# Optimization experiments

Measured on AMD Instinct MI355X. Metric: run time of the kernel, lower is better.

Reference implementation:

```python
import math
import jax
import jax.numpy as jnp
from jax import lax
import numpy as np

D_MODEL = 1024
BATCH = 16
SEQ = 2048
DEPTH = 2
DEC_BATCH = 2
DEC_SEQ = 16384

BRANCH_W = 512
N_BRANCH = 3
HY_W = BRANCH_W
HY_ORDER = 2
HY_SHORT = 3
HY_EMB = 33
HY_FILTER_HIDDEN = 64
HY_FAST_PCT = 0.3
HY_SLOW_PCT = 1.5
HY_TARGET = 1e-2
MLA_HEADS = 4
MLA_NOPE = 128
MLA_ROPE = 64
MLA_V = 128
MLA_Q_LORA = 256
MLA_KV_LORA = 128
ROPE_THETA = 10000.0
Q_BLOCK = 128
GDN_HEADS = 4
GDN_DK = 128
GDN_DV = 128
GDN_CONV = 3
GDN_CHUNK = 64
D_FF = -(-8 * D_MODEL // (3 * 256)) * 256
NORM_EPS = 1e-6

IN_SIZES = (
    (HY_ORDER + 1) * HY_W,
    MLA_Q_LORA,
    MLA_KV_LORA + MLA_ROPE,
    GDN_HEADS * (2 * GDN_DK + GDN_DV),
    GDN_HEADS * GDN_DV,
    2 * GDN_HEADS,
    2 * GDN_HEADS,
    N_BRANCH * D_MODEL,
)
D_IN = sum(IN_SIZES)


def rms_norm(x, g):
    xf = x.astype(jnp.float32)
    y = xf * lax.rsqrt(jnp.mean(xf * xf, axis=-1, keepdims=True) + NORM_EPS)
    return (y * g.astype(jnp.float32)).astype(x.dtype)


def centred_dwconv(x, w):
    k = w.shape[0]
    p = k // 2
    L = x.shape[1]
    xp = jnp.pad(x, ((0, 0), (p, p), (0, 0)))
    out = xp[:, 0:L] * w[0]
    for i in range(1, k):
        out = out + xp[:, i:i + L] * w[i]
    return out


def hyena_filter_bank(L, w1, b1, freq, w2, b2, w3):
    f32 = jnp.float32
    t = jnp.linspace(0.0, 1.0, L, dtype=f32)[:, None]
    bands = (HY_EMB - 1) // 2
    wpos = (2.0 * math.pi / L) * jnp.arange(L, dtype=f32)[:, None]
    fr = jnp.linspace(1e-4, bands - 1, bands, dtype=f32)[None, :]
    feats = jnp.concatenate([t, jnp.cos(fr * wpos), -jnp.sin(fr * wpos)], axis=-1)
    freq = freq.astype(f32)
    h = jnp.sin(freq * (feats @ w1.astype(f32) + b1.astype(f32)))
    h = jnp.sin(freq * (h @ w2.astype(f32) + b2.astype(f32)))
    h = (h @ w3.astype(f32)).reshape(L, HY_ORDER, 2, HY_W)
    deltas = jnp.abs(jnp.linspace(math.log(HY_TARGET) / HY_SLOW_PCT,
                                  math.log(HY_TARGET) / HY_FAST_PCT, HY_W, dtype=f32))
    h = h * jnp.exp(-t * deltas)[:, None, None, :]
    fwd = h[:, :, 0]
    bwd = h[1:, :, 1][::-1]
    kern = jnp.concatenate([fwd, jnp.zeros((1, HY_ORDER, HY_W), f32), bwd], axis=0)
    kern = kern / jnp.sum(jnp.abs(kern), axis=0, keepdims=True)
    return jnp.fft.rfft(kern, axis=0)


def hyena_mixer(u, conv_w, conv_b, w1, b1, freq, w2, b2, w3, skip):
    L = u.shape[1]
    u = (centred_dwconv(u, conv_w) + conv_b).astype(jnp.float32)
    x1, x2, v = jnp.split(u, 3, axis=-1)
    kf = hyena_filter_bank(L, w1, b1, freq, w2, b2, w3)
    z = v
    for o, gate in enumerate((x1, x2)):
        zf = jnp.fft.rfft(z, n=2 * L, axis=1)
        conv = jnp.fft.irfft(zf * kf[None, :, o], n=2 * L, axis=1)[:, :L]
        z = gate * (conv + skip[o].astype(jnp.float32) * z)
    return z


def rope_tables(L):
    half = MLA_ROPE // 2
    inv = ROPE_THETA ** (-jnp.arange(half, dtype=jnp.float32) / half)
    ang = jnp.arange(L, dtype=jnp.float32)[:, None] * inv[None, :]
    return jnp.cos(ang), jnp.sin(ang)


def apply_rope(x, cos, sin):
    x1, x2 = jnp.split(x, 2, axis=-1)
    return jnp.concatenate([x1 * cos - x2 * sin, x2 * cos + x1 * sin], axis=-1).astype(x.dtype)


def mla_mixer(q_lat, kv_lat, q_norm, wq_b, kv_norm, wkv_b):
    B, L, _ = q_lat.shape
    q = (rms_norm(q_lat, q_norm) @ wq_b).reshape(B, L, MLA_HEADS, MLA_NOPE + MLA_ROPE)
    q_nope, q_pe = q[..., :MLA_NOPE], q[..., MLA_NOPE:]
    c_kv, k_pe = kv_lat[..., :MLA_KV_LORA], kv_lat[..., MLA_KV_LORA:]
    kv = (rms_norm(c_kv, kv_norm) @ wkv_b).reshape(B, L, MLA_HEADS, MLA_NOPE + MLA_V)
    k_nope, v = kv[..., :MLA_NOPE], kv[..., MLA_NOPE:]
    cos, sin = rope_tables(L)
    q_pe = apply_rope(q_pe, cos[:, None, :], sin[:, None, :])
    k_pe = apply_rope(k_pe, cos, sin)
    scale = (MLA_NOPE + MLA_ROPE) ** -0.5
    nblk = L // Q_BLOCK
    qn_b = jnp.moveaxis(q_nope.reshape(B, nblk, Q_BLOCK, MLA_HEADS, MLA_NOPE), 1, 0)
    qp_b = jnp.moveaxis(q_pe.reshape(B, nblk, Q_BLOCK, MLA_HEADS, MLA_ROPE), 1, 0)

    def attend(args):
        qn, qp = args
        s = (jnp.einsum('bqhd,bkhd->bhqk', qn, k_nope)
             + jnp.einsum('bqhr,bkr->bhqk', qp, k_pe))
        p = jax.nn.softmax(s.astype(jnp.float32) * scale, axis=-1).astype(v.dtype)
        return jnp.einsum('bhqk,bkhd->bqhd', p, v)

    o = lax.map(attend, (qn_b, qp_b))
    return jnp.moveaxis(o, 0, 1).reshape(B, L, MLA_HEADS * MLA_V)


def l2_normalise(x):
    return x * lax.rsqrt(jnp.sum(x * x, axis=-1, keepdims=True) + NORM_EPS)


def chunk_gated_delta(q, k, v, g, beta):
    B, L, H, DK = q.shape
    DV = v.shape[-1]
    C = GDN_CHUNK
    N = L // C

    def chunks(t):
        return jnp.swapaxes(t.reshape(B, N, C, H, t.shape[-1]), 2, 3)

    q, k, v = chunks(q), chunks(k), chunks(v)
    g = jnp.swapaxes(g.reshape(B, N, C, H), 2, 3)
    beta = jnp.swapaxes(beta.reshape(B, N, C, H), 2, 3)
    gc = jnp.cumsum(g, axis=-1)
    idx = jnp.arange(C)
    causal = idx[:, None] >= idx[None, :]
    strict = idx[:, None] > idx[None, :]
    decay_mask = jnp.exp(jnp.where(causal, gc[..., :, None] - gc[..., None, :], -jnp.inf))
    kb = k * beta[..., None]
    vb = v * beta[..., None]
    a_strict = jnp.where(strict, jnp.einsum('bnhid,bnhjd->bnhij', kb, k) * decay_mask, 0.0)
    m = a_strict + jnp.eye(C, dtype=q.dtype)
    rhs = jnp.concatenate([vb, kb * jnp.exp(gc)[..., None]], axis=-1)
    sol = lax.linalg.triangular_solve(m, rhs, left_side=True, lower=True, unit_diagonal=True)
    u, w = sol[..., :DV], sol[..., DV:]
    attn_qk = jnp.einsum('bnhid,bnhjd->bnhij', q, k) * decay_mask
    q_dec = q * jnp.exp(gc)[..., None]
    k_dec = k * jnp.exp(gc[..., -1:] - gc)[..., None]
    chunk_decay = jnp.exp(gc[..., -1])

    def step(S, xs):
        w_c, u_c, qd, kd, aqk, dec = xs
        v_new = u_c - jnp.einsum('bhcd,bhde->bhce', w_c, S)
        o = jnp.einsum('bhcd,bhde->bhce', qd, S) + jnp.einsum('bhij,bhje->bhie', aqk, v_new)
        S = S * dec[..., None, None] + jnp.einsum('bhcd,bhce->bhde', kd, v_new)
        return S, o

    xs = tuple(jnp.moveaxis(t, 1, 0) for t in (w, u, q_dec, k_dec, attn_qk, chunk_decay))
    S0 = jnp.zeros((B, H, DK, DV), q.dtype)
    _, o = lax.scan(step, S0, xs)
    return jnp.transpose(o, (1, 0, 3, 2, 4)).reshape(B, L, H, DV)


def gdn_mixer(qkv, z, b_raw, a_raw, conv_w, a_log, dt_bias, out_norm):
    B, L, _ = qkv.shape
    f32 = jnp.float32
    qkv = jax.nn.silu(centred_dwconv(qkv, conv_w).astype(f32))
    nqk = GDN_HEADS * GDN_DK
    q = l2_normalise(qkv[..., :nqk].reshape(B, L, GDN_HEADS, GDN_DK)) * (GDN_DK ** -0.5)
    k = l2_normalise(qkv[..., nqk:2 * nqk].reshape(B, L, GDN_HEADS, GDN_DK))
    v = qkv[..., 2 * nqk:].reshape(B, L, GDN_HEADS, GDN_DV)
    beta = jax.nn.sigmoid(b_raw.astype(f32)).reshape(B, L, 2, GDN_HEADS)
    g = (-jnp.exp(a_log.astype(f32))
         * jax.nn.softplus(a_raw.astype(f32).reshape(B, L, 2, GDN_HEADS) + dt_bias.astype(f32)))
    o_f = chunk_gated_delta(q, k, v, g[:, :, 0], beta[:, :, 0])
    flip = lambda t: jnp.flip(t, axis=1)
    o_b = flip(chunk_gated_delta(flip(q), flip(k), flip(v), flip(g[:, :, 1]), flip(beta[:, :, 1])))
    o = rms_norm(o_f + o_b, out_norm) * jax.nn.silu(z.astype(f32).reshape(B, L, GDN_HEADS, GDN_DV))
    return o.reshape(B, L, GDN_HEADS * GDN_DV)


def trunk_layer(x, norm_mix_pre, norm_mix_post, norm_ffn_pre, norm_ffn_post, w_in,
                hy_conv_w, hy_conv_b, hy_ffn_w1, hy_ffn_b1, hy_sin_freq, hy_ffn_w2, hy_ffn_b2,
                hy_ffn_w3, hy_skip, mla_q_norm, mla_wq_b, mla_kv_norm, mla_wkv_b,
                gdn_conv_w, gdn_a_log, gdn_dt_bias, gdn_out_norm,
                w_branch, w_out, w_gate, w_up, w_down):
    B, L, _ = x.shape
    dt = x.dtype
    h = rms_norm(x, norm_mix_pre)
    proj = h @ w_in
    points = [int(p) for p in np.cumsum(IN_SIZES)[:-1]]
    hy_in, mla_q, mla_kv, gdn_qkv, gdn_z, gdn_b, gdn_a, gate_logits = jnp.split(proj, points, axis=-1)
    o_hy = hyena_mixer(hy_in, hy_conv_w, hy_conv_b, hy_ffn_w1, hy_ffn_b1, hy_sin_freq,
                       hy_ffn_w2, hy_ffn_b2, hy_ffn_w3, hy_skip)
    o_mla = mla_mixer(mla_q, mla_kv, mla_q_norm, mla_wq_b, mla_kv_norm, mla_wkv_b)
    o_gdn = gdn_mixer(gdn_qkv, gdn_z, gdn_b, gdn_a, gdn_conv_w, gdn_a_log, gdn_dt_bias, gdn_out_norm)
    gates = jax.nn.sigmoid(gate_logits.astype(jnp.float32)).astype(dt).reshape(B, L, N_BRANCH, D_MODEL)
    branches = (o_hy, o_mla, o_gdn)
    merged = gates[:, :, 0] * (branches[0].astype(dt) @ w_branch[0])
    for i in range(1, N_BRANCH):
        merged = merged + gates[:, :, i] * (branches[i].astype(dt) @ w_branch[i])
    x = x + rms_norm(merged @ w_out, norm_mix_post)
    h = rms_norm(x, norm_ffn_pre)
    f = (jax.nn.silu(h @ w_gate) * (h @ w_up)) @ w_down
    return x + rms_norm(f, norm_ffn_post)


def setup_inputs(seed: int = 0) -> dict:
    key = jax.random.key(seed)
    ks = iter(jax.random.split(key, 40))
    f32 = jnp.float32

    def nrm(shape, scale):
        return scale * jax.random.normal(next(ks), shape, f32)

    def gain(shape):
        return 1.0 + 0.05 * jax.random.normal(next(ks), shape, f32)

    D = D_MODEL
    x_prompt = nrm((BATCH, SEQ, D), 1.0)
    x_sample = nrm((DEC_BATCH, DEC_SEQ, D), 1.0)
    a_log = jnp.log(jax.random.uniform(next(ks), (DEPTH, 2, GDN_HEADS), f32, 1.0, 16.0))
    dt0 = jnp.exp(jax.random.uniform(next(ks), (DEPTH, 2, GDN_HEADS), f32,
                                     math.log(1e-3), math.log(1e-1)))
    dt_bias = dt0 + jnp.log(-jnp.expm1(-dt0))
    return {
        "x_prompt": x_prompt,
        "x_sample": x_sample,
        "norm_mix_pre": gain((DEPTH, D)),
        "norm_mix_post": gain((DEPTH, D)),
        "norm_ffn_pre": gain((DEPTH, D)),
        "norm_ffn_post": gain((DEPTH, D)),
# ... rest of the reference not shown
```

## Files before the change

kernel.hip:

```cpp
#include <hip/hip_runtime.h>
#include <hip/hip_cooperative_groups.h>
#include <cstdio>
#include <cmath>
namespace cg = cooperative_groups;

typedef unsigned short bf16;
using bf16x8 = __attribute__((ext_vector_type(8))) short;
using f32x4 = __attribute__((ext_vector_type(4))) float;
#define DI __device__ __forceinline__
#define NTHR 512
#define MFMA16(a, b, c) __builtin_amdgcn_mfma_f32_16x16x32_bf16((a), (b), (c), 0, 0, 0)

constexpr int DM = 1024;
constexpr int T = 32768;
constexpr int DFF = 2816;
constexpr int DIN = 7120;
constexpr float EPS = 1e-6f;

constexpr size_t E_WIN = 4224ull * 1024, E_WGT = 3072ull * 1024, E_WQ = 768ull * 256, E_WKV = 1024ull * 128,
                 E_WBR = 3ull * 1024 * 512, E_WOUT = 1024ull * 1024, E_WGU = 5632ull * 1024, E_WDN = 1024ull * 2816;
constexpr size_t EO_WIN = 0, EO_WGT = EO_WIN + E_WIN, EO_WQ = EO_WGT + E_WGT, EO_WKV = EO_WQ + E_WQ, EO_WBR = EO_WKV + E_WKV,
                 EO_WOUT = EO_WBR + E_WBR, EO_WGU = EO_WOUT + E_WOUT, EO_WDN = EO_WGU + E_WGU, E_WL = EO_WDN + E_WDN;
constexpr size_t OFF_W = 0;
constexpr size_t SZ_WL = E_WL * 2;
// ... 28 lines not shown
constexpr size_t SZ_HYSCR_BLK = 4ull * 16384 * 8;
constexpr size_t OFF_F = OFF_B;
constexpr size_t SZ_B = 4 * SZ_T512 + 256 * SZ_HYSCR_BLK;
constexpr size_t OFF_C = OFF_B + SZ_B;
constexpr size_t OFF_Q = OFF_C, OFF_K = OFF_Q + (size_t)T * 768 * 2, OFF_VT = OFF_K + (size_t)T * 768 * 2;
constexpr size_t OFF_D = OFF_VT + SZ_T512;
constexpr size_t OFF_GQ = OFF_D, OFF_GK = OFF_GQ + SZ_T512, OFF_GV = OFF_GK + SZ_T512;
constexpr size_t OFF_OF = OFF_GV;
constexpr size_t OFF_XB = OFF_GV + SZ_T512;
constexpr size_t WS_NEED = OFF_XB + (size_t)T * 1024 * 2;

constexpr size_t DYN_LDS = 152 * 1024;

struct Params {
  const float* in[29];
  float* out;
  char* ws;
};

struct Ctx {
  const float* const* in;
  float* out;
  char* ws;
  char* smem;
  int layer, group, nseq, L, logL;
  const float* xin;
  float* xout;
};

DI int otid() { int t = (int)__builtin_amdgcn_workitem_id_x(); asm volatile("" : "+v"(t)); return t; }
typedef __bf16 nbf16x2 __attribute__((ext_vector_type(2)));
DI bf16 f2bf(float x) { const __bf16 h = (__bf16)x; return __builtin_bit_cast(unsigned short, h); }
DI float bf2f(bf16 b) { return __uint_as_float(((unsigned)b) << 16); }
DI unsigned pack2(float a, float b) { nbf16x2 v; v[0] = (__bf16)a; v[1] = (__bf16)b; return __builtin_bit_cast(unsigned, v); }
DI float lo16(unsigned u) { return __uint_as_float(u << 16); }
DI float hi16(unsigned u) { return __uint_as_float(u & 0xffff0000u); }
DI float sigmoidf_(float x) { return 1.f / (1.f + __expf(-x)); }
DI float siluf_(float x) { return x / (1.f + __expf(-x)); }
DI void unpack8(uint4 v, float* f) {
  f[0] = lo16(v.x); f[1] = hi16(v.x); f[2] = lo16(v.y); f[3] = hi16(v.y);
  f[4] = lo16(v.z); f[5] = hi16(v.z); f[6] = lo16(v.w); f[7] = hi16(v.w);
}
DI uint4 pack8(const float* f) {
  uint4 v; v.x = pack2(f[0], f[1]); v.y = pack2(f[2], f[3]); v.z = pack2(f[4], f[5]); v.w = pack2(f[6], f[7]); return v;
}
DI float cos2pi(float x) { return __builtin_amdgcn_cosf(x); }
DI float sin2pi(float x) { return __builtin_amdgcn_sinf(x); }
DI float fast_sin(float x) { float r = x * 0.15915494309189535f; r -= floorf(r); return sin2pi(r); }

template <class F>
DI void convT(bf16* dst, int N, int K, const float* src, const float* src2, int ld, const float* gain, F cmap, bf16* tile) {
  const int tid = otid();
  const int tilesN = N / 64, tilesK = K / 64;
  for (int it = blockIdx.x; it < tilesN * tilesK; it += gridDim.x) {
    const int tn = it % tilesN, tk = it / tilesN;
    for (int e = tid; e < 4096; e += NTHR) {
      const int kk = e >> 6, nn = e & 63;
      const int k = tk * 64 + kk, n = tn * 64 + nn;
      const int sc = cmap(n);
      float v = 0.f;
      if (sc >= 0) {
        const float* s = (sc & (1 << 28)) ? src2 : src;
        v = s[(size_t)k * ld + (sc & ((1 << 28) - 1))];
        if (gain) v *= gain[k];
      }
      tile[nn * 66 + kk] = f2bf(v);
    }
    __syncthreads();
    for (int e = tid; e < 4096; e += NTHR) {
      const int nn = e >> 6, kk = e & 63;
      dst[(size_t)(tn * 64 + nn) * K + tk * 64 + kk] = tile[nn * 66 + kk];
    }
    __syncthreads();
  }
}

DI void phase_weights(const Ctx& c) {
  bf16* tile = (bf16*)c.smem;
  for (int layer = 0; layer < 2; ++layer) {
    bf16* W = (bf16*)(c.ws + OFF_W + layer * SZ_WL);
    const float* w_in = c.in[6] + (size_t)layer * DM * DIN;
    const float* g_mix = c.in[2] + layer * DM;
    const float* g_ffn = c.in[4] + layer * DM;
    convT(W + EO_WIN, 4224, 1024, w_in, w_in, DIN, g_mix, [](int n) -> int {
      if (n < 1792) return n;
      if (n < 2048) return (n - 1792 < 192) ? n : -1;
      if (n < 3584) return 1984 + (n - 2048);
      if (n < 4096) return 3520 + (n - 3584);
      return (n - 4096 < 16) ? 4032 + (n - 4096) : -1; }, tile);
    convT(W + EO_WGT, 3072, 1024, w_in, w_in, DIN, g_mix, [](int n) -> int { return 4048 + n; }, tile);
    convT(W + EO_WQ, 768, 256, c.in[17] + (size_t)layer * 256 * 768, nullptr, 768, c.in[16] + layer * 256, [](int n) -> int { return n; }, tile);
    convT(W + EO_WKV, 1024, 128, c.in[19] + (size_t)layer * 128 * 1024, nullptr, 1024, c.in[18] + layer * 128, [](int n) -> int { return n; }, tile);
    for (int b = 0; b < 3; ++b)
      convT(W + EO_WBR + (size_t)b * 1024 * 512, 1024, 512, c.in[24] + ((size_t)layer * 3 + b) * 512 * 1024, nullptr, 1024, nullptr, [](int n) -> int { return n; }, tile);
    convT(W + EO_WOUT, 1024, 1024, c.in[25] + (size_t)layer * DM * DM, nullptr, 1024, nullptr, [](int n) -> int { return n; }, tile);
    convT(W + EO_WGU, 5632, 1024, c.in[26] + (size_t)layer * DM * DFF, c.in[27] + (size_t)layer * DM * DFF, DFF, g_ffn, [](int n) -> int {
      const int grp = n >> 5, w = n & 31;
      return (w < 16) ? (grp * 16 + w) : ((grp * 16 + w - 16) | (1 << 28)); }, tile);
    convT(W + EO_WDN, 1024, 2816, c.in[28] + (size_t)layer * DFF * DM, nullptr, 1024, nullptr, [](int n) -> int { return n; }, tile);
  }
}

DI void phase_filter_mlp(const Ctx& c) {
  float* feats = (float*)c.smem;
  float* h1 = feats + 8 * 36;
  const int tid = otid(), nn = tid >> 6, j = tid & 63;
  const int per_layer = 2048 / 8 + 16384 / 8;
  for (int it = blockIdx.x; it < 2 * per_layer; it += gridDim.x) {
    const int layer = it / per_layer; int r = it % per_layer;
    int L, n0; bf16* H2t;
    if (r < 256) { L = 2048; n0 = r * 8; H2t = (bf16*)(c.ws + OFF_H2 + layer * SZ_H2L); }
    else { L = 16384; n0 = (r - 256) * 8; H2t = (bf16*)(c.ws + OFF_H2 + layer * SZ_H2L) + 64 * 2048; }
    const float* w1 = c.in[9] + layer * 33 * 64;
    const float* b1 = c.in[10] + layer * 64;
    const float* fq = c.in[11] + layer * 64;
    const float* w2 = c.in[12] + layer * 64 * 64;
    const float* b2 = c.in[13] + layer * 64;
    const int n = n0 + nn;
    if (j < 33) {
      float f;
      if (j == 0) f = (float)n / (float)(L - 1);
      else {
        const int b = (j - 1) & 15;
        const float fr = 1e-4f + (float)b * ((15.0f - 1e-4f) / 15.0f);
        double rev = (double)fr * (double)n / (double)L;
        const float fr_ = (float)(rev - floor(rev));
        f = (j <= 16) ? cos2pi(fr_) : -sin2pi(fr_);
      }
      feats[nn * 36 + j] = f;
    }
    __syncthreads();
    float a = b1[j];
    for (int f = 0; f < 33; ++f) a += feats[nn * 36 + f] * w1[f * 64 + j];
    h1[nn * 64 + j] = fast_sin(fq[j] * a);
    __syncthreads();
    float a2 = b2[j];
    for (int f = 0; f < 64; ++f) a2 += h1[nn * 64 + f] * w2[f * 64 + j];
    H2t[(size_t)j * L + n] = f2bf(fast_sin(fq[j] * a2));
    __syncthreads();
  }
}

using u32x4 = __attribute__((ext_vector_type(4))) unsigned;
DI u32x4 cvt8(f32x4 a, f32x4 b) { u32x4 o; o[0] = pack2(a[0], a[1]); o[1] = pack2(a[2], a[3]); o[2] = pack2(b[0], b[1]); o[3] = pack2(b[2], b[3]); return o; }
DI void ld16(const bf16* p, u32x4& o0, u32x4& o1) { o0 = *(const u32x4*)p; o1 = *(const u32x4*)(p + 8); }
DI void ld16(const float* p, u32x4& o0, u32x4& o1) {
  const f32x4 a = *(const f32x4*)p, b = *(const f32x4*)(p + 4), c = *(const f32x4*)(p + 8), d = *(const f32x4*)(p + 12);
  o0 = cvt8(a, b); o1 = cvt8(c, d);
}

constexpr int GLD = 72;
constexpr size_t GEMM_LDS = 2ull * 128 * GLD * 2;

DI void acc_zero(f32x4 (&acc)[4][2]) {
#pragma unroll
  for (int i = 0; i < 4; ++i)
#pragma unroll
    for (int j = 0; j < 2; ++j) acc[i][j] = f32x4{0.f, 0.f, 0.f, 0.f};
}

template <typename AT>
DI void gemm_mainloop(f32x4 (&acc)[4][2], const AT* A, int lda, const bf16* Bt, int ldb, int K, bf16* As, bf16* Bs) {
  const int tid = otid(), lane = tid & 63, wave = tid >> 6;
  const int wm = wave >> 2, wn = wave & 3;
  const int lr = tid >> 2, ls = (tid & 3) * 16;
  const AT* ap = A + (size_t)lr * lda + ls;
  const bf16* bp = Bt + (size_t)lr * ldb + ls;
  u32x4 ra0, ra1, rb0, rb1;
  ld16(ap, ra0, ra1); ld16(bp, rb0, rb1);
  const int fr = lane & 15, fq = (lane >> 4) * 8;
  for (int k0 = 0; k0 < K; k0 += 64) {
    __syncthreads();
// ... 81 lines not shown
  G3_ISSUE(0, 0)
  if (nk > 1) G3_ISSUE(1, 1)
  int st = 0;
  for (int kt = 0; kt < nk; ++kt) {
    if (kt + 1 < nk) wait_vm<NL>(); else wait_vm<0>();
    RAW_BARRIER();
    if (kt + 2 < nk) { const int st2 = (st + 2 >= 3) ? st - 1 : st + 2; G3_ISSUE(kt + 2, st2) }
    const bf16* sp = lds + st * G3_STAGE;
#pragma unroll
    for (int kk = 0; kk < 2; ++kk) {
      bf16x8 a[MI], b[NJ];
#pragma unroll
      for (int i = 0; i < MI; ++i) a[i] = *(const bf16x8*)(sp + (aoff[i] ^ (kk << 5)));
#pragma unroll
      for (int j = 0; j < NJ; ++j) b[j] = *(const bf16x8*)(sp + (boff[j] ^ (kk << 5)));
#pragma unroll
      for (int i = 0; i < MI; ++i)
#pragma unroll
        for (int j = 0; j < NJ; ++j) acc[i][j] = MFMA16(a[i], b[j], acc[i][j]);
    }
    st = (st == 2) ? 0 : st + 1;
  }
#undef G3_ISSUE
}
#define ACC2_FOREACH(WM_, MI_, NJ_, BODY)                                                  \
  {                                                                                        \
    const int lane_ = otid() & 63, wave_ = otid() >> 6;                                    \
    const int wm_ = wave_ / (8 / WM_), wn_ = wave_ % (8 / WM_);                            \
    _Pragma("unroll") for (int i = 0; i < MI_; ++i) _Pragma("unroll") for (int j = 0; j < NJ_; ++j) \
    _Pragma("unroll") for (int r = 0; r < 4; ++r) {                                        \
      const int row = wm_ * 16 * MI_ + i * 16 + (lane_ >> 4) * 4 + r;                      \
      const int col = wn_ * 16 * NJ_ + j * 16 + (lane_ & 15);                              \
      BODY                                                                                 \
    }                                                                                      \
  }
template <int BN_OUT> DI void ct_put(bf16* lds, int row, int col, float v) { lds[row * (BN_OUT + 8) + col] = f2bf(v); }
template <int BM, int BN_OUT>
DI void ct_flush(bf16* lds, bf16* dst, int ldd) {
  __syncthreads();
  constexpr int CH = BN_OUT / 8;
  for (int id = otid(); id < BM * CH; id += NTHR) {
    const int row = id / CH, ch = id - row * CH;
    *(u32x4*)(dst + (size_t)row * ldd + ch * 8) = *(const u32x4*)(lds + row * (BN_OUT + 8) + ch * 8);
  }
}
template <typename AT>
DI void compute_rstd2(const AT* A, int lda, int Kn, float* rstd, int rows) {
  const int tid = otid();
  const int tpr = NTHR / rows;
  const int row = tid / tpr, part = tid % tpr;
  const AT* p = A + (size_t)row * lda + part * (Kn / tpr);
  float s = 0.f;
  for (int k = 0; k < Kn / tpr; ++k) { const float v = ld_f(p + k); s += v * v; }
  s += __shfl_xor(s, 1); if (tpr == 4) s += __shfl_xor(s, 2);
  __syncthreads();
  if (part == 0) rstd[row] = rsqrtf(s / (float)Kn + EPS);
  __syncthreads();
}

#define ACC_FOREACH(BODY)                                                                  \
  {                                                                                        \
    const int lane_ = otid() & 63, wave_ = otid() >> 6;                          \
    const int wm_ = wave_ >> 2, wn_ = wave_ & 3;                                           \
    _Pragma("unroll") for (int i = 0; i < 4; ++i) _Pragma("unroll") for (int j = 0; j < 2; ++j) \
    _Pragma("unroll") for (int r = 0; r < 4; ++r) {                                        \
      const int row = wm_ * 64 + i * 16 + (lane_ >> 4) * 4 + r;                            \
      const int col = wn_ * 32 + j * 16 + (lane_ & 15);                                    \
      BODY                                                                                 \
    }                                                                                      \
  }

DI void phase_x2bf(const Ctx& c) {
  bf16* XB = (bf16*)(c.ws + OFF_XB);
  for (size_t i = ((size_t)blockIdx.x * NTHR + otid()) * 8; i < (size_t)T * DM; i += (size_t)gridDim.x * NTHR * 8) {
    const f32x4 a = *(const f32x4*)(c.xin + i), b = *(const f32x4*)(c.xin + i + 4);
    *(u32x4*)(XB + i) = cvt8(a, b);
  }
}
DI void phase_inproj(const Ctx& c) {
  bf16* lds = (bf16*)c.smem; float* rstd = (float*)(c.smem + GEMM3_LDS);
  const bf16* Wt = (const bf16*)(c.ws + OFF_W + c.layer * SZ_WL) + EO_WIN;
  const bf16* XB = (const bf16*)(c.ws + OFF_XB);
  int last_mt = -1;
  for (int tile = blockIdx.x; tile < 128 * 33; tile += gridDim.x) {
    const int mt = tile & 127, nt = tile >> 7;
    if (mt != last_mt) { compute_rstd2<float>(c.xin + (size_t)mt * 256 * DM, DM, DM, rstd, 256); last_mt = mt; }
    f32x4 acc[4][4]; acc2_zero<4, 4>(acc);
    gemm2<4, 4, 4, bf16>(acc, XB + (size_t)mt * 256 * DM, DM, Wt + (size_t)nt * 128 * DM, DM, DM, lds);
    bf16* dst; int ldd, c0;
    if (nt < 12) { dst = (bf16*)(c.ws + OFF_PHY); ldd = 1536; c0 = nt * 128; }
    else if (nt < 14) { dst = (bf16*)(c.ws + OFF_PMQ); ldd = 256; c0 = (nt - 12) * 128; }
    else if (nt < 16) { dst = (bf16*)(c.ws + OFF_PMKV); ldd = 256; c0 = (nt - 14) * 128; }
    else if (nt < 28) { dst = (bf16*)(c.ws + OFF_PGQKV); ldd = 1536; c0 = (nt - 16) * 128; }
    else if (nt < 32) { dst = (bf16*)(c.ws + OFF_PGZ); ldd = 512; c0 = (nt - 28) * 128; }
    else { dst = (bf16*)(c.ws + OFF_PGBA); ldd = 128; c0 = 0; }
    __syncthreads();
    ACC2_FOREACH(4, 4, 4, ct_put<128>(lds, row, col, acc[i][j][r] * rstd[row]);)
    ct_flush<256, 128>(lds, dst + (size_t)(mt * 256) * ldd + c0, ldd);
  }
}

DI void phase_hyconv(const Ctx& c) {
  bf16* tileT = (bf16*)c.smem;
  const bf16* P = (const bf16*)(c.ws + OFF_PHY);
  const float* cw = c.in[7] + (size_t)c.layer * 3 * 1536;
  const float* cb = c.in[8] + (size_t)c.layer * 1536;
  const int tid = otid();
  const int L = c.L;
  for (int it = blockIdx.x; it < (T / 64) * 24; it += gridDim.x) {
    const int tt = it % (T / 64), ct = it / (T / 64);
    const int t0 = tt * 64, c0 = ct * 64;
    {
      const int tr = tid >> 3, cs = (tid & 7) * 8;
      const int tok = t0 + tr, n = tok & (L - 1);
      float cur[8], prv[8], nxt[8];
      unpack8(*(const uint4*)(P + (size_t)tok * 1536 + c0 + cs), cur);
      if (n > 0) unpack8(*(const uint4*)(P + (size_t)(tok - 1) * 1536 + c0 + cs), prv);
      else { for (int e = 0; e < 8; ++e) prv[e] = 0.f; }
      if (n < L - 1) unpack8(*(const uint4*)(P + (size_t)(tok + 1) * 1536 + c0 + cs), nxt);
      else { for (int e = 0; e < 8; ++e) nxt[e] = 0.f; }
#pragma unroll
      for (int e = 0; e < 8; ++e) {
        const int ch = c0 + cs + e;
        const float v = prv[e] * cw[ch] + cur[e] * cw[1536 + ch] + nxt[e] * cw[3072 + ch] + cb[ch];
        tileT[(cs + e) * 72 + tr] = f2bf(v);
      }
    }
    __syncthreads();
    {
      const int ch = tid >> 3, ts = (tid & 7) * 8;
      const int cg_ = c0 + ch, part = cg_ >> 9, cc = cg_ & 511;
      const int seq = t0 >> c.logL, n0 = t0 & (L - 1);
      bf16* dst = (bf16*)(c.ws + OFF_X1 + (size_t)part * SZ_T512) + ((size_t)(seq * 512 + cc)) * L + n0 + ts;
      *(uint4*)dst = *(const uint4*)(tileT + ch * 72 + ts);
    }
    __syncthreads();
  }
}

DI void phase_mla_proj(const Ctx& c) {
  bf16* lds = (bf16*)c.smem; float* rstd = (float*)(c.smem + GEMM3_LDS);
  const bf16* W = (const bf16*)(c.ws + OFF_W + c.layer * SZ_WL);
  const bf16* Pq = (const bf16*)(c.ws + OFF_PMQ);
  const bf16* Pkv = (const bf16*)(c.ws + OFF_PMKV);
  bf16* Q = (bf16*)(c.ws + OFF_Q); bf16* Kb = (bf16*)(c.ws + OFF_K); bf16* Vt = (bf16*)(c.ws + OFF_VT);
  const int L = c.L;
  int last_mt = -1;
  for (int tile = blockIdx.x; tile < 256 * 6; tile += gridDim.x) {
    const int mt = tile & 255, nt = tile >> 8;
    const bf16* A = Pq + (size_t)mt * 128 * 256;
    if (mt != last_mt) { compute_rstd2<bf16>(A, 256, 256, rstd, 128); last_mt = mt; }
    f32x4 acc[2][4]; acc2_zero<2, 4>(acc);
    gemm2<4, 2, 4, bf16>(acc, A, 256, W + EO_WQ + (size_t)nt * 128 * 256, 256, 256, lds);
    __syncthreads();
    ACC2_FOREACH(4, 2, 4, ct_put<128>(lds, row, col, acc[i][j][r] * rstd[row]);)
    ct_flush<128, 128>(lds, Q + (size_t)(mt * 128) * 768 + nt * 128, 768);
  }
  last_mt = -1;
  for (int tile = blockIdx.x; tile < 256 * 8; tile += gridDim.x) {
    const int mt = tile & 255, nt = tile >> 8;
    const bf16* A = Pkv + (size_t)mt * 128 * 256;
    if (mt != last_mt) { compute_rstd2<bf16>(A, 256, 128, rstd, 128); last_mt = mt; }
    f32x4 acc[2][4]; acc2_zero<2, 4>(acc);
    gemm2<4, 2, 4, bf16>(acc, A, 256, W + EO_WKV + (size_t)nt * 128 * 128, 128, 128, lds);
    const int h = nt >> 1;
    if ((nt & 1) == 0) {
      __syncthreads();
      ACC2_FOREACH(4, 2, 4, ct_put<128>(lds, row, col, acc[i][j][r] * rstd[row]);)
      ct_flush<128, 128>(lds, Kb + (size_t)(mt * 128) * 768 + h * 192, 768);
    } else {
      const int lane = otid() & 63, wave = otid() >> 6, wm = wave >> 1, wn = wave & 1;
#pragma unroll
      for (int i = 0; i < 2; ++i)
#pragma unroll
        for (int j = 0; j < 4; ++j) {
          const int row0 = wm * 32 + i * 16 + (lane >> 4) * 4;
          const int col = wn * 64 + j * 16 + (lane & 15);
          const int tok = mt * 128 + row0;
          const int seq = tok >> c.logL, n = tok & (L - 1);
          uint2 v;
          v.x = pack2(acc[i][j][0] * rstd[row0], acc[i][j][1] * rstd[row0 + 1]);
          v.y = pack2(acc[i][j][2] * rstd[row0 + 2], acc[i][j][3] * rstd[row0 + 3]);
          *(uint2*)(Vt + ((size_t)((seq * 4 + h) * 128 + col)) * L + n) = v;
        }
    }
  }
}

DI void phase_gdn_prep(const Ctx& c) {
  const bf16* P = (const bf16*)(c.ws + OFF_PGQKV);
  const bf16* Pba = (const bf16*)(c.ws + OFF_PGBA);
  const float* cw = c.in[20] + (size_t)c.layer * 3 * 1536;
  const float* a_log = c.in[21] + c.layer * 8;
  const float* dt_b = c.in[22] + c.layer * 8;
  float* BETA = (float*)(c.ws + OFF_BETA); float* G = (float*)(c.ws + OFF_G);
  const int lane = otid() & 63, wave = otid() >> 6;
  const int L = c.L;
  for (int tok = blockIdx.x * 8 + wave; tok < T; tok += gridDim.x * 8) {
    const int n = tok & (L - 1);
#pragma unroll
    for (int part = 0; part < 3; ++part) {
      const int col = part * 512 + lane * 8;
      float cur[8], prv[8], nxt[8], v[8];
      unpack8(*(const uint4*)(P + (size_t)tok * 1536 + col), cur);
      if (n > 0) unpack8(*(const uint4*)(P + (size_t)(tok - 1) * 1536 + col), prv);
      else { for (int e = 0; e < 8; ++e) prv[e] = 0.f; }
      if (n < L - 1) unpack8(*(const uint4*)(P + (size_t)(tok + 1) * 1536 + col), nxt);
      else { for (int e = 0; e < 8; ++e) nxt[e] = 0.f; }
      float ss = 0.f;
#pragma unroll
      for (int e = 0; e < 8; ++e) {
        const float x = prv[e] * cw[col + e] + cur[e] * cw[1536 + col + e] + nxt[e] * cw[3072 + col + e];
        v[e] = siluf_(x); ss += v[e] * v[e];
      }
      if (part < 2) {
        ss += __shfl_xor(ss, 1); ss += __shfl_xor(ss, 2); ss += __shfl_xor(ss, 4); ss += __shfl_xor(ss, 8);
        float inv = rsqrtf(ss + EPS);
        if (part == 0) inv *= 0.08838834764831845f;
#pragma unroll
        for (int e = 0; e < 8; ++e) v[e] *= inv;
      }
      bf16* dst = (bf16*)(c.ws + OFF_GQ + (size_t)part * SZ_T512) + (size_t)tok * 512 + lane * 8;
      *(uint4*)dst = pack8(v);
    }
    if (lane < 8) {
      const float braw = bf2f(Pba[(size_t)tok * 128 + lane]);
      const float araw = bf2f(Pba[(size_t)tok * 128 + 8 + lane]);
      BETA[(size_t)tok * 8 + lane] = 1.f / (1.f + __expf(-braw));
      const float x = araw + dt_b[lane];
      const float sp = fmaxf(x, 0.f) + __logf(1.f + __expf(-fabsf(x)));
      G[(size_t)tok * 8 + lane] = -__expf(a_log[lane]) * sp;
    }
  }
}

DI void phase_rope(const Ctx& c) {
  bf16* Q = (bf16*)(c.ws + OFF_Q); bf16* Kb = (bf16*)(c.ws + OFF_K);
  const bf16* Pkv = (const bf16*)(c.ws + OFF_PMKV);
  const int L = c.L;
  for (size_t idx = (size_t)blockIdx.x * NTHR + otid(); idx < (size_t)T * 32; idx += (size_t)gridDim.x * NTHR) {
    const int tok = (int)(idx >> 5), d = (int)(idx & 31);
    const int n = tok & (L - 1);
    const float inv = __builtin_amdgcn_exp2f(-(float)d * (13.287712379549449f / 32.0f));
    const float ang = (float)n * inv;
    const double rev = (double)ang * 0.15915494309189535;
    const float frv = (float)(rev - floor(rev));
    const float sn = sin2pi(frv), cs = cos2pi(frv);
#pragma unroll
    for (int h = 0; h < 4; ++h) {
      bf16* q = Q + (size_t)tok * 768 + h * 192 + 128;
      const float x1 = bf2f(q[d]), x2 = bf2f(q[d + 32]);
      q[d] = f2bf(x1 * cs - x2 * sn); q[d + 32] = f2bf(x2 * cs + x1 * sn);
    }
    const float k1 = bf2f(Pkv[(size_t)tok * 256 + 128 + d]), k2 = bf2f(Pkv[(size_t)tok * 256 + 128 + d + 32]);
    const bf16 o1 = f2bf(k1 * cs - k2 * sn), o2 = f2bf(k2 * cs + k1 * sn);
#pragma unroll
    for (int h = 0; h < 4; ++h) {
      bf16* k = Kb + (size_t)tok * 768 + h * 192 + 128;
      k[d] = o1; k[d + 32] = o2;
    }
  }
}

DI void phase_gdn_c1(const Ctx& c) {
  const int tid = otid(), half = tid >> 8, ht = tid & 255, hw = ht >> 6, lane = tid & 63;
  char* base = c.smem + half * 54272;
  bf16* ks = (bf16*)base;
  bf16* qs = ks + 64 * 136;
  float* Am = (float*)(base + 2 * 64 * 136 * 2);
  float* gcs = Am + 64 * 68;
  float* bs = gcs + 64;
  const bf16* GQ = (const bf16*)(c.ws + OFF_GQ); const bf16* GK = (const bf16*)(c.ws + OFF_GK); const bf16* GV = (const bf16*)(c.ws + OFF_GV);
  const float* BETA = (const float*)(c.ws + OFF_BETA); const float* G = (const float*)(c.ws + OFF_G);
  float* GC = (float*)(c.ws + OFF_GC);
  bf16* CW = (bf16*)(c.ws + OFF_CW); bf16* CU = (bf16*)(c.ws + OFF_CU); bf16* CAQK = (bf16*)(c.ws + OFF_CAQK);
  const int L = c.L, NC = L / 64;
  const int nitems = T / 64 * 8;
  for (int pr = blockIdx.x; pr * 2 < nitems; pr += gridDim.x) {
    const int item = pr * 2 + half;
    const int lnc = c.logL - 6; const int n = item & (NC - 1), dir = (item >> lnc) & 1, sh = item >> (lnc + 1), h = sh & 3, seq = sh >> 2;
    const int tokb = seq * L;
    auto pos = [&](int i) -> int { return dir ? (L - 1 - (n * 64 + i)) : (n * 64 + i); };
#pragma unroll
    for (int r = 0; r < 4; ++r) {
      const int idx = ht + 256 * r, row = idx >> 4, seg = (idx & 15) * 8;
      const size_t g = (size_t)(tokb + pos(row)) * 512 + h * 128 + seg;
      *(uint4*)(ks + row * 136 + seg) = *(const uint4*)(GK + g);
      *(uint4*)(qs + row * 136 + seg) = *(const uint4*)(GQ + g);
    }
    if (ht < 64) {
      const size_t g = (size_t)(tokb + pos(ht)) * 8 + dir * 4 + h;
      gcs[ht] = G[g]; bs[ht] = BETA[g];
    }
    __syncthreads();
    if (ht == 0) { float s = 0.f; for (int i = 0; i < 64; ++i) { s += gcs[i]; gcs[i] = s; } }
    __syncthreads();
    {
      f32x4 kk[4], qk[4];
#pragma unroll
      for (int j = 0; j < 4; ++j) { kk[j] = f32x4{0.f, 0.f, 0.f, 0.f}; qk[j] = f32x4{0.f, 0.f, 0.f, 0.f}; }
      const int fr = lane & 15, fq = (lane >> 4) * 8;
#pragma unroll
      for (int k0 = 0; k0 < 128; k0 += 32) {
        const bf16x8 ak = *(const bf16x8*)(ks + (hw * 16 + fr) * 136 + k0 + fq);
        const bf16x8 aq = *(const bf16x8*)(qs + (hw * 16 + fr) * 136 + k0 + fq);
#pragma unroll
        for (int j = 0; j < 4; ++j) {
          const bf16x8 b = *(const bf16x8*)(ks + (j * 16 + fr) * 136 + k0 + fq);
          kk[j] = MFMA16(ak, b, kk[j]); qk[j] = MFMA16(aq, b, qk[j]);
        }
// ... 160 lines not shown
      *(uint2*)(St + (jj * 16 + fr) * 136 + w * 16 + q4) = p;
    }
    if (n + 1 < NC) stage();
    __syncthreads();
  }
}

using u32x2 = __attribute__((ext_vector_type(2))) unsigned;
using f32x16 = __attribute__((ext_vector_type(16))) float;
#define MFMA32(a, b, c) __builtin_amdgcn_mfma_f32_32x32x16_bf16((a), (b), (c), 0, 0, 0)
DI void attn_item(const Ctx& c, int item) {
  const int tid = otid(), lane = tid & 63, w = tid >> 6;
  const int L = c.L, nqt = L >> 8;
  const int lq = c.logL - 8; const int qt = item & (nqt - 1), h = (item >> lq) & 3, seq = item >> (lq + 2);
  constexpr int KSZ = 64 * 200, VSZ = 128 * 72;
  bf16* Ks = (bf16*)c.smem;
  bf16* Vs = Ks + 2 * KSZ;
  const bf16* Q = (const bf16*)(c.ws + OFF_Q); const bf16* Kb = (const bf16*)(c.ws + OFF_K); const bf16* Vt = (const bf16*)(c.ws + OFF_VT);
  bf16* Og = (bf16*)(c.ws + OFF_OMLA);
  const int r32 = lane & 31, hh = lane >> 5;
  const int tq0 = seq * L + qt * 256 + w * 32;
  bf16x8 bq[12];
#pragma unroll
  for (int ks = 0; ks < 12; ++ks) bq[ks] = *(const bf16x8*)(Q + (size_t)(tq0 + r32) * 768 + h * 192 + ks * 16 + 8 * hh);
  float m_ = -1e30f, l_ = 0.f;
  f32x16 oacc[4];
#pragma unroll
  for (int dt = 0; dt < 4; ++dt)
#pragma unroll
    for (int i = 0; i < 16; ++i) oacc[dt][i] = 0.f;
  const float sc = 0.07216878364870322f * 1.4426950408889634f;
  const bf16* Kg = Kb + (size_t)seq * L * 768 + h * 192;
  const bf16* Vg = Vt + (size_t)(seq * 4 + h) * 128 * L;
  int krow[3], kseg[3];
#pragma unroll
  for (int r = 0; r < 3; ++r) { const int idx = tid + NTHR * r; krow[r] = idx / 24; kseg[r] = (idx % 24) * 8; }
  const int vrow0 = tid >> 3, vseg = (tid & 7) * 8;
  const int vpos = (vseg & 48) + ((vseg >> 3) & 1) * 4;
  u32x4 rk[3], rv[2];
  const int ntile = L >> 6;
#define ATT_LOAD(KT)                                                                                    \
  { _Pragma("unroll") for (int r = 0; r < 3; ++r) rk[r] = *(const u32x4*)(Kg + (size_t)((KT) * 64 + krow[r]) * 768 + kseg[r]); \
    _Pragma("unroll") for (int r = 0; r < 2; ++r) rv[r] = *(const u32x4*)(Vg + (size_t)(vrow0 + 64 * r) * L + (KT) * 64 + vseg); }
#define ATT_STORE(BUF)                                                                                  \
  { _Pragma("unroll") for (int r = 0; r < 3; ++r) *(u32x4*)(Ks + (BUF) * KSZ + krow[r] * 200 + kseg[r]) = rk[r];              \
    _Pragma("unroll") for (int r = 0; r < 2; ++r) {                                                                             \
      bf16* vd_ = Vs + (BUF) * VSZ + (vrow0 + 64 * r) * 72 + vpos;                                                              \
      u32x2 lo_, hi_; lo_[0] = rv[r][0]; lo_[1] = rv[r][1]; hi_[0] = rv[r][2]; hi_[1] = rv[r][3];                               \
      *(u32x2*)vd_ = lo_; *(u32x2*)(vd_ + 8) = hi_; } }
  __syncthreads();
  ATT_LOAD(0)
  ATT_STORE(0)
  if (ntile > 1) ATT_LOAD(1)
  __syncthreads();
  for (int kt = 0; kt < ntile; ++kt) {
    const bf16* ks_ = Ks + (kt & 1) * KSZ; const bf16* vs_ = Vs + (kt & 1) * VSZ;
    f32x16 s[2];
#pragma unroll
    for (int kg = 0; kg < 2; ++kg)
#pragma unroll
      for (int i = 0; i < 16; ++i) s[kg][i] = 0.f;
#pragma unroll
    for (int ks = 0; ks < 12; ++ks)
#pragma unroll
      for (int kg = 0; kg < 2; ++kg) {
        const bf16x8 a = *(const bf16x8*)(ks_ + (kg * 32 + r32) * 200 + ks * 16 + 8 * hh);
        s[kg] = MFMA32(a, bq[ks], s[kg]);
      }
    float mx = s[0][0];
#pragma unroll
    for (int kg = 0; kg < 2; ++kg)
#pragma unroll
      for (int i = 0; i < 16; ++i) mx = fmaxf(mx, s[kg][i]);
    mx = fmaxf(mx, __shfl_xor(mx, 32));
    const float mn = fmaxf(m_, mx * sc);
    const float alpha = __builtin_amdgcn_exp2f(m_ - mn);
    m_ = mn;
    float ps = 0.f;
#pragma unroll
    for (int kg = 0; kg < 2; ++kg)
#pragma unroll
      for (int i = 0; i < 16; ++i) { s[kg][i] = __builtin_amdgcn_exp2f(s[kg][i] * sc - mn); ps += s[kg][i]; }
    l_ = l_ * alpha + ps;
#pragma unroll
    for (int dt = 0; dt < 4; ++dt)
#pragma unroll
      for (int i = 0; i < 16; ++i) oacc[dt][i] *= alpha;
#pragma unroll
    for (int kg = 0; kg < 2; ++kg)
#pragma unroll
      for (int st = 0; st < 2; ++st) {
        u32x4 pb;
        pb[0] = pack2(s[kg][8 * st + 0], s[kg][8 * st + 1]); pb[1] = pack2(s[kg][8 * st + 2], s[kg][8 * st + 3]);
        pb[2] = pack2(s[kg][8 * st + 4], s[kg][8 * st + 5]); pb[3] = pack2(s[kg][8 * st + 6], s[kg][8 * st + 7]);
        const bf16x8 pbv = __builtin_bit_cast(bf16x8, pb);
#pragma unroll
        for (int dt = 0; dt < 4; ++dt) {
          const bf16x8 av = *(const bf16x8*)(vs_ + (dt * 32 + r32) * 72 + kg * 32 + 16 * st + 8 * hh);
          oacc[dt] = MFMA32(av, pbv, oacc[dt]);
        }
      }
    if (kt + 1 < ntile) ATT_STORE((kt + 1) & 1)
    if (kt + 2 < ntile) ATT_LOAD(kt + 2)
    __syncthreads();
  }
#undef ATT_LOAD
#undef ATT_STORE
  float l = l_;
  l += __shfl_xor(l, 32);
  const float inv = 1.f / l;
#pragma unroll
  for (int dt = 0; dt < 4; ++dt)
#pragma unroll
    for (int g = 0; g < 4; ++g) {
      u32x2 o; o[0] = pack2(oacc[dt][4 * g] * inv, oacc[dt][4 * g + 1] * inv); o[1] = pack2(oacc[dt][4 * g + 2] * inv, oacc[dt][4 * g + 3] * inv);
      *(u32x2*)(Og + (size_t)(tq0 + r32) * 512 + h * 128 + dt * 32 + 8 * g + 4 * hh) = o;
    }
}

typedef float v2f __attribute__((ext_vector_type(2)));
DI v2f vcmul(v2f a, v2f b) { return a.xx * b + a.yy * v2f{-b.y, b.x}; }
DI v2f vcmulc(v2f a, v2f b) { return a.xx * v2f{b.x, -b.y} + a.yy * v2f{b.y, b.x}; }
DI float2 cmul(float2 a, float2 b) { return make_float2(a.x * b.x - a.y * b.y, a.x * b.y + a.y * b.x); }
template <bool INV>
DI void fft_lds(float2* buf_, int L, int logL, int gtid, int NTG) {
  v2f* buf = (v2f*)buf_;
  if (!INV) {
    int s = L >> 1;
    if (logL & 1) {
      const float is2 = 0.5f / (float)s;
#pragma unroll 4
      for (int t = gtid; t < (L >> 1); t += NTG) {
        const int k = t & (s - 1), i = ((t - k) << 1) | k, j = i + s;
        const v2f a = buf[i], b = buf[j];
        const float fr = (float)k * is2;
        const v2f w = v2f{cos2pi(fr), sin2pi(fr)};
        buf[i] = a + b;
        buf[j] = vcmulc(a - b, w);
      }
      __syncthreads();
      s >>= 1;
    }
    for (; s >= 2; s >>= 2) {
      const int S = s >> 1;
      const float i4 = 0.25f / (float)S;
#pragma unroll 4
      for (int t = gtid; t < (L >> 2); t += NTG) {
        const int k = t & (S - 1), base = ((t - k) << 2) | k;
        const v2f a0 = buf[base], a1 = buf[base + S], a2 = buf[base + 2 * S], a3 = buf[base + 3 * S];
        const float fr = (float)k * i4;
        const v2f w1 = v2f{cos2pi(fr), sin2pi(fr)};
        const v2f w2 = vcmul(w1, w1);
        const v2f x0 = a0 + a2;
        const v2f x2 = vcmulc(a0 - a2, w1);
        const v2f x1 = a1 + a3;
        const v2f d13 = vcmulc(a1 - a3, w1);
        const v2f x3 = v2f{d13.y, -d13.x};
        buf[base] = x0 + x1;
        buf[base + S] = vcmulc(x0 - x1, w2);
        buf[base + 2 * S] = x2 + x3;
        buf[base + 3 * S] = vcmulc(x2 - x3, w2);
      }
      __syncthreads();
    }
  } else {
    int S = 1;
    const int nf = logL >> 1;
    for (int f = 0; f < nf; ++f, S <<= 2) {
      const float i4 = 0.25f / (float)S;
#pragma unroll 4
      for (int t = gtid; t < (L >> 2); t += NTG) {
        const int k = t & (S - 1), base = ((t - k) << 2) | k;
        const v2f p0 = buf[base], p1 = buf[base + S], p2 = buf[base + 2 * S], p3 = buf[base + 3 * S];
        const float fr = (float)k * i4;
        const v2f w1 = v2f{cos2pi(fr), sin2pi(fr)};
        const v2f w2 = vcmul(w1, w1);
        const v2f b1 = vcmul(p1, w2), b3 = vcmul(p3, w2);
        const v2f q0 = p0 + b1, q1 = p0 - b1, q2 = p2 + b3, q3 = p2 - b3;
        const v2f c2 = vcmul(q2, w1);
        const v2f t3 = vcmul(q3, w1); const v2f c3 = v2f{-t3.y, t3.x};
        buf[base] = q0 + c2;
        buf[base + 2 * S] = q0 - c2;
        buf[base + S] = q1 + c3;
        buf[base + 3 * S] = q1 - c3;
      }
      __syncthreads();
    }
    if (logL & 1) {
      const int s = L >> 1;
      const float is2 = 0.5f / (float)s;
#pragma unroll 4
      for (int t = gtid; t < (L >> 1); t += NTG) {
        const int k = t & (s - 1), i = ((t - k) << 1) | k, j = i + s;
        const v2f a = buf[i];
        const float fr = (float)k * is2;
        const v2f b = vcmul(buf[j], v2f{cos2pi(fr), sin2pi(fr)});
        buf[i] = a + b;
        buf[j] = a - b;
      }
      __syncthreads();
    }
  }
}

DI void hyena_item(const Ctx& c, int ch, float* red) {
  const int tid = otid(), lane = tid & 63, w = tid >> 6;
  const int L = c.L, logL = c.logL;
  const int G = (L == 2048) ? 4 : 1;
  const int NTG = NTHR / G, grp = tid / NTG, gtid = tid - grp * NTG;
  float2* buf0 = (float2*)c.smem;
  float2* bufg = buf0 + (size_t)grp * L;
  float* w3s = (float*)(c.smem + (size_t)G * L * 8);
  float2* HFB = (float2*)(c.ws + OFF_HYSCR + (size_t)blockIdx.x * SZ_HYSCR_BLK);
  float2* SPEC = HFB + 16384;
  float2* PART = HFB + 3 * 16384 + (size_t)grp * L;
  const bf16* H2t = (const bf16*)(c.ws + OFF_H2 + c.layer * SZ_H2L) + (c.group ? 64 * 2048 : 0);
  const float* w3 = c.in[14] + (size_t)c.layer * 64 * 2048;
  const float delta = fabsf(-3.0701134573253943f + (float)ch * ((-15.350567286626972f + 3.0701134573253943f) / 511.0f));
  const float tden = 1.0f / (float)(L - 1);
  const float i2L = 0.5f / (float)L;
  const int npairs = c.nseq >> 1;
  for (int o = 0; o < 2; ++o) {
    __syncthreads();
    if (tid < 128) w3s[tid] = w3[(size_t)(tid & 63) * 2048 + (2 * o + (tid >> 6)) * 512 + ch];
    __syncthreads();
    float asum = 0.f;
    for (int n2 = tid * 2; n2 < L; n2 += NTHR * 2) {
      float hf0 = 0.f, hb0 = 0.f, hf1 = 0.f, hb1 = 0.f;
#pragma unroll 16
      for (int j = 0; j < 64; ++j) {
        const unsigned hv = *(const unsigned*)(H2t + (size_t)j * L + n2);
        const float h0 = lo16(hv), h1 = hi16(hv), wf = w3s[j], wb = w3s[64 + j];
        hf0 += h0 * wf; hb0 += h0 * wb; hf1 += h1 * wf; hb1 += h1 * wb;
      }
      const float d0 = __expf(-((float)n2 * tden) * delta), d1 = __expf(-((float)(n2 + 1) * tden) * delta);
      hf0 *= d0; hb0 *= d0; hf1 *= d1; hb1 *= d1;
      buf0[n2] = make_float2(hf0, hb0); buf0[n2 + 1] = make_float2(hf1, hb1);
      asum += fabsf(hf0) + (n2 > 0 ? fabsf(hb0) : 0.f) + fabsf(hf1) + fabsf(hb1);
    }
#pragma unroll
    for (int m = 32; m >= 1; m >>= 1) asum += __shfl_xor(asum, m);
    if (lane == 0) red[w] = asum;
    __syncthreads();
    float tot = 0.f;
#pragma unroll
    for (int i = 0; i < 8; ++i) tot += red[i];
    const float inv = 1.f / tot;
    for (int n = tid; n < L; n += NTHR) { const float2 v = buf0[n]; HFB[n] = make_float2(v.x * inv, v.y * inv); }
    __syncthreads();
    for (int p = 0; p < 2; ++p) {
#pragma unroll 4
      for (int n = tid; n < L; n += NTHR) {
        const float hfn = HFB[n].x;
        const float hbm = (n > 0) ? HFB[L - n].y : 0.f;
        if (p == 0) buf0[n] = make_float2(hfn + hbm, 0.f);
        else {
          const float v = hfn - hbm; const float fr = (float)n * i2L;
          buf0[n] = make_float2(v * cos2pi(fr), -v * sin2pi(fr));
        }
      }
      __syncthreads();
      fft_lds<false>(buf0, L, logL, tid, NTHR);
      for (int n = tid; n < L; n += NTHR) SPEC[p * 16384 + n] = buf0[n];
      __syncthreads();
    }
    const float skip = c.in[15][(size_t)c.layer * 1024 + o * 512 + ch];
    const float scale = 0.5f / (float)L;
    const bf16* zin = (const bf16*)(c.ws + (o == 0 ? OFF_V : OFF_Z1));
    const bf16* gate = (const bf16*)(c.ws + (o == 0 ? OFF_X1 : OFF_X2));
    bf16* zo = (bf16*)(c.ws + (o == 0 ? OFF_Z1 : OFF_ZOUT));
    for (int pr0 = 0; pr0 < npairs; pr0 += G) {
      const int pr = pr0 + grp;
      const size_t r0 = ((size_t)(2 * pr) * 512 + ch) * L, r1 = ((size_t)(2 * pr + 1) * 512 + ch) * L;
      for (int p = 0; p < 2; ++p) {
#pragma unroll 4
        for (int n = gtid; n < L; n += NTG) {
          const float a = bf2f(zin[r0 + n]), b = bf2f(zin[r1 + n]);
          if (p == 0) bufg[n] = make_float2(a, b);
          else {
            const float fr = (float)n * i2L; const float cs = cos2pi(fr), sn = sin2pi(fr);
            bufg[n] = make_float2(a * cs + b * sn, b * cs - a * sn);
          }
        }
        __syncthreads();
        fft_lds<false>(bufg, L, logL, gtid, NTG);
#pragma unroll 4
        for (int n = gtid; n < L; n += NTG) bufg[n] = cmul(bufg[n], SPEC[p * 16384 + n]);
        __syncthreads();
        fft_lds<true>(bufg, L, logL, gtid, NTG);
        if (p == 0) {
#pragma unroll 4
          for (int n = gtid; n < L; n += NTG) PART[n] = bufg[n];
        } else {
  #pragma unroll 4
        for (int n = gtid; n < L; n += NTG) {
            const float2 y = bufg[n], pt = PART[n];
            const float fr = (float)n * i2L; const float cs = cos2pi(fr), sn = sin2pi(fr);
            const float cx = (pt.x + (y.x * cs - y.y * sn)) * scale;
            const float cy = (pt.y + (y.x * sn + y.y * cs)) * scale;
            const float z0 = bf2f(zin[r0 + n]), z1 = bf2f(zin[r1 + n]);
            const float g0 = bf2f(gate[r0 + n]), g1 = bf2f(gate[r1 + n]);
            zo[r0 + n] = f2bf(g0 * (cx + skip * z0));
            zo[r1 + n] = f2bf(g1 * (cy + skip * z1));
          }
        }
        __syncthreads();
      }
    }
  }
}

DI void phase_post_mix(const Ctx& c) {
  const int tid = otid(), lane = tid & 63, wave = tid >> 6;
  const bf16* OFp = (const bf16*)(c.ws + OFF_OF); const bf16* OBp = (const bf16*)(c.ws + OFF_OB);
  const bf16* Z = (const bf16*)(c.ws + OFF_PGZ);
  const float* on = c.in[23] + c.layer * 128;
  bf16* Og = (bf16*)(c.ws + OFF_OGDN);
  for (int tok = blockIdx.x * 8 + wave; tok < T; tok += gridDim.x * 8) {
    float a[8], b[8], z[8], v[8];
    unpack8(*(const uint4*)(OFp + (size_t)tok * 512 + lane * 8), a);
    unpack8(*(const uint4*)(OBp + (size_t)tok * 512 + lane * 8), b);
// ... 303 lines not shown
```

Measured before the change: 18.95 ms.

## Drop padded in-proj tile, skip unneeded rescale, widen Hyena filter vectorization

Packs the GDN beta/alpha columns into the padding slack of the MLA kv projection block, which shrinks the in-projection GEMM from 33 to 32 column tiles and removes a separate output buffer. In attention, the O-accumulator rescale is skipped when every lane's alpha equals 1. The Hyena filter evaluation loads four bf16 values per thread instead of two. For L=2048 the FFT groups go from 4 to 8 per block, which needs more shared memory and leaves fewer threads per group.

Result: no change. 18.58 ms (-2.0%).

```diff
diff --git a/kernel.hip b/kernel.hip
--- a/kernel.hip
+++ b/kernel.hip
@@ -134,12 +134,11 @@
     const float* w_in = c.in[6] + (size_t)layer * DM * DIN;
     const float* g_mix = c.in[2] + layer * DM;
     const float* g_ffn = c.in[4] + layer * DM;
-    convT(W + EO_WIN, 4224, 1024, w_in, w_in, DIN, g_mix, [](int n) -> int {
-      if (n < 1792) return n;
-      if (n < 2048) return (n - 1792 < 192) ? n : -1;
+    convT(W + EO_WIN, 4096, 1024, w_in, w_in, DIN, g_mix, [](int n) -> int {
+      if (n < 1984) return n;
+      if (n < 2048) return (n < 2000) ? 4032 + (n - 1984) : -1;
       if (n < 3584) return 1984 + (n - 2048);
-      if (n < 4096) return 3520 + (n - 3584);
-      return (n - 4096 < 16) ? 4032 + (n - 4096) : -1; }, tile);
+      return 3520 + (n - 3584); }, tile);
     convT(W + EO_WGT, 3072, 1024, w_in, w_in, DIN, g_mix, [](int n) -> int { return 4048 + n; }, tile);
     convT(W + EO_WQ, 768, 256, c.in[17] + (size_t)layer * 256 * 768, nullptr, 768, c.in[16] + layer * 256, [](int n) -> int { return n; }, tile);
     convT(W + EO_WKV, 1024, 128, c.in[19] + (size_t)layer * 128 * 1024, nullptr, 1024, c.in[18] + layer * 128, [](int n) -> int { return n; }, tile);
@@ -387,7 +386,7 @@
   const bf16* Wt = (const bf16*)(c.ws + OFF_W + c.layer * SZ_WL) + EO_WIN;
   const bf16* XB = (const bf16*)(c.ws + OFF_XB);
   int last_mt = -1;
-  for (int tile = blockIdx.x; tile < 128 * 33; tile += gridDim.x) {
+  for (int tile = blockIdx.x; tile < 128 * 32; tile += gridDim.x) {
     const int mt = tile & 127, nt = tile >> 7;
     if (mt != last_mt) { compute_rstd2<float>(c.xin + (size_t)mt * 256 * DM, DM, DM, rstd, 256); last_mt = mt; }
     f32x4 acc[4][4]; acc2_zero<4, 4>(acc);
@@ -397,8 +396,7 @@
     else if (nt < 14) { dst = (bf16*)(c.ws + OFF_PMQ); ldd = 256; c0 = (nt - 12) * 128; }
     else if (nt < 16) { dst = (bf16*)(c.ws + OFF_PMKV); ldd = 256; c0 = (nt - 14) * 128; }
     else if (nt < 28) { dst = (bf16*)(c.ws + OFF_PGQKV); ldd = 1536; c0 = (nt - 16) * 128; }
-    else if (nt < 32) { dst = (bf16*)(c.ws + OFF_PGZ); ldd = 512; c0 = (nt - 28) * 128; }
-    else { dst = (bf16*)(c.ws + OFF_PGBA); ldd = 128; c0 = 0; }
+    else { dst = (bf16*)(c.ws + OFF_PGZ); ldd = 512; c0 = (nt - 28) * 128; }
     __syncthreads();
     ACC2_FOREACH(4, 4, 4, ct_put<128>(lds, row, col, acc[i][j][r] * rstd[row]);)
     ct_flush<256, 128>(lds, dst + (size_t)(mt * 256) * ldd + c0, ldd);
@@ -494,7 +492,7 @@
 
 DI void phase_gdn_prep(const Ctx& c) {
   const bf16* P = (const bf16*)(c.ws + OFF_PGQKV);
-  const bf16* Pba = (const bf16*)(c.ws + OFF_PGBA);
+  const bf16* Pba = (const bf16*)(c.ws + OFF_PMKV) + 192;
   const float* cw = c.in[20] + (size_t)c.layer * 3 * 1536;
   const float* a_log = c.in[21] + c.layer * 8;
   const float* dt_b = c.in[22] + c.layer * 8;
@@ -529,8 +527,8 @@
       *(uint4*)dst = pack8(v);
     }
     if (lane < 8) {
-      const float braw = bf2f(Pba[(size_t)tok * 128 + lane]);
-      const float araw = bf2f(Pba[(size_t)tok * 128 + 8 + lane]);
+      const float braw = bf2f(Pba[(size_t)tok * 256 + lane]);
+      const float araw = bf2f(Pba[(size_t)tok * 256 + 8 + lane]);
       BETA[(size_t)tok * 8 + lane] = 1.f / (1.f + __expf(-braw));
       const float x = araw + dt_b[lane];
       const float sp = fmaxf(x, 0.f) + __logf(1.f + __expf(-fabsf(x)));
@@ -857,10 +855,12 @@
 #pragma unroll
       for (int i = 0; i < 16; ++i) { s[kg][i] = __builtin_amdgcn_exp2f(s[kg][i] * sc - mn); ps += s[kg][i]; }
     l_ = l_ * alpha + ps;
-#pragma unroll
-    for (int dt = 0; dt < 4; ++dt)
-#pragma unroll
-      for (int i = 0; i < 16; ++i) oacc[dt][i] *= alpha;
+    if (__builtin_amdgcn_ballot_w64(alpha != 1.0f) != 0ull) {
+#pragma unroll
+      for (int dt = 0; dt < 4; ++dt)
+#pragma unroll
+        for (int i = 0; i < 16; ++i) oacc[dt][i] *= alpha;
+    }
 #pragma unroll
     for (int kg = 0; kg < 2; ++kg)
 #pragma unroll
@@ -981,7 +981,7 @@
 DI void hyena_item(const Ctx& c, int ch, float* red) {
   const int tid = otid(), lane = tid & 63, w = tid >> 6;
   const int L = c.L, logL = c.logL;
-  const int G = (L == 2048) ? 4 : 1;
+  const int G = (L == 2048) ? 8 : 1;
   const int NTG = NTHR / G, grp = tid / NTG, gtid = tid - grp * NTG;
   float2* buf0 = (float2*)c.smem;
   float2* bufg = buf0 + (size_t)grp * L;
@@ -1000,18 +1000,24 @@
     if (tid < 128) w3s[tid] = w3[(size_t)(tid & 63) * 2048 + (2 * o + (tid >> 6)) * 512 + ch];
     __syncthreads();
     float asum = 0.f;
-    for (int n2 = tid * 2; n2 < L; n2 += NTHR * 2) {
-      float hf0 = 0.f, hb0 = 0.f, hf1 = 0.f, hb1 = 0.f;
+    for (int n4 = tid * 4; n4 < L; n4 += NTHR * 4) {
+      float hf[4] = {0.f, 0.f, 0.f, 0.f}, hb[4] = {0.f, 0.f, 0.f, 0.f};
 #pragma unroll 16
       for (int j = 0; j < 64; ++j) {
-        const unsigned hv = *(const unsigned*)(H2t + (size_t)j * L + n2);
-        const float h0 = lo16(hv), h1 = hi16(hv), wf = w3s[j], wb = w3s[64 + j];
-        hf0 += h0 * wf; hb0 += h0 * wb; hf1 += h1 * wf; hb1 += h1 * wb;
-      }
-      const float d0 = __expf(-((float)n2 * tden) * delta), d1 = __expf(-((float)(n2 + 1) * tden) * delta);
-      hf0 *= d0; hb0 *= d0; hf1 *= d1; hb1 *= d1;
-      buf0[n2] = make_float2(hf0, hb0); buf0[n2 + 1] = make_float2(hf1, hb1);
-      asum += fabsf(hf0) + (n2 > 0 ? fabsf(hb0) : 0.f) + fabsf(hf1) + fabsf(hb1);
+        const u32x2 hv = *(const u32x2*)(H2t + (size_t)j * L + n4);
+        const float wf = w3s[j], wb = w3s[64 + j];
+        const float h0 = lo16(hv[0]), h1 = hi16(hv[0]), h2 = lo16(hv[1]), h3 = hi16(hv[1]);
+        hf[0] += h0 * wf; hb[0] += h0 * wb; hf[1] += h1 * wf; hb[1] += h1 * wb;
+        hf[2] += h2 * wf; hb[2] += h2 * wb; hf[3] += h3 * wf; hb[3] += h3 * wb;
+      }
+#pragma unroll
+      for (int e = 0; e < 4; ++e) {
+        const int n = n4 + e;
+        const float d = __expf(-((float)n * tden) * delta);
+        const float f_ = hf[e] * d, b_ = hb[e] * d;
+        buf0[n] = make_float2(f_, b_);
+        asum += fabsf(f_) + (n > 0 ? fabsf(b_) : 0.f);
+      }
     }
 #pragma unroll
     for (int m = 32; m >= 1; m >>= 1) asum += __shfl_xor(asum, m);
```
